# Optimization experiments

Measured on AMD Instinct MI355X. Metric: run time of the kernel, lower is better.

Reference implementation:

```python
"""Hybrid post-norm (DeepNorm) decoder trunk, DEPTH layers, causal.

Each layer (Conformer-style macaron with DeepNorm post-LayerNorm):
  x <- LN(alpha*x + 0.5*SwiGLU_1(x))
  x <- LN(alpha*x + HybridMixer(x))
  x <- LN(alpha*x + 0.5*SwiGLU_2(x))
HybridMixer: one combined input projection whose columns are partitioned among
three parallel head groups reading the same (already normalised) stream:
  A  Conformer conv module   (256 channels: GLU -> causal depthwise conv k=31 -> LN -> swish)
  B  forgetting attention    (4 heads x 64, cumulative log-forget-gate logit bias, no rotary)
  C  dilated sliding-window  (8 heads x 64, rotary, (window,dilation) in (128,1),(512,4),(2048,16),
                              branches merged by their softmax denominators)
Group outputs are concatenated (256+256+512 = D_MODEL) into one output projection.
Input x: (BATCH, SEQ, D_MODEL) float32. Output: (BATCH, SEQ, D_MODEL).
"""
import jax, jax.numpy as jnp
from jax import lax
import numpy as np

D_MODEL = 1024
BATCH = 4
SEQ = 4096
DEPTH = 2

HEAD_DIM = 64
CONV_CH = D_MODEL // 4
FOX_HEADS = (D_MODEL // 4) // HEAD_DIM
DIL_HEADS = (D_MODEL // 2) // HEAD_DIM
FOX_W = FOX_HEADS * HEAD_DIM
DIL_W = DIL_HEADS * HEAD_DIM
CONV_K = 31
DIL_CONFIGS = ((128, 1), (512, 4), (2048, 16))
BLK = 128
ROPE_THETA = 10000.0
D_FF = 2816
ALPHA = (2 * DEPTH) ** 0.25
BETA = (8 * DEPTH) ** -0.25
LN_EPS = 1e-5
FORGET_BIAS_CENTER = 3.0
IN_WIDTHS = (CONV_CH, CONV_CH, FOX_W, FOX_W, FOX_W, FOX_HEADS, DIL_W, DIL_W, DIL_W)
IN_COLS = sum(IN_WIDTHS)
SPLIT_POINTS = tuple(int(v) for v in np.cumsum(IN_WIDTHS)[:-1])


def layer_norm(x, g, b):
    xf = x.astype(jnp.float32)
    mu = jnp.mean(xf, axis=-1, keepdims=True)
    var = jnp.mean(jnp.square(xf - mu), axis=-1, keepdims=True)
    return ((xf - mu) * lax.rsqrt(var + LN_EPS)).astype(x.dtype) * g + b


def swiglu_ffn(x, w_in, w_out):
    gate, up = jnp.split(x @ w_in, 2, axis=-1)
    return (jax.nn.silu(gate) * up) @ w_out


def rope(t, positions):
    inv = 1.0 / (ROPE_THETA ** (jnp.arange(0, HEAD_DIM, 2, dtype=jnp.float32) / HEAD_DIM))
    ang = positions.astype(jnp.float32)[:, None] * inv[None, :]
    ang = jnp.concatenate([ang, ang], axis=-1)
    cos = jnp.cos(ang).astype(t.dtype)
    sin = jnp.sin(ang).astype(t.dtype)
    t1, t2 = jnp.split(t, 2, axis=-1)
    return t * cos + jnp.concatenate([-t2, t1], axis=-1) * sin


def conv_module(val, gate, conv_w, conv_b, g, b):
    u = val * jax.nn.sigmoid(gate)
    u = lax.conv_general_dilated(
        u, conv_w[:, None, :].astype(u.dtype), window_strides=(1,),
        padding=[(CONV_K - 1, 0)], dimension_numbers=('NWC', 'WIO', 'NWC'),
        feature_group_count=CONV_CH) + conv_b
    return jax.nn.silu(layer_norm(u, g, b))


def forgetting_attention(q, k, v, f_logit, f_bias):
    bsz, nh, s_len, dh = q.shape
    log_f = jax.nn.log_sigmoid((f_logit + f_bias).astype(jnp.float32))
    cum = jnp.cumsum(log_f, axis=1).transpose(0, 2, 1)
    nq = s_len // BLK
    qb = q.reshape(bsz, nh, nq, BLK, dh).transpose(2, 0, 1, 3, 4)
    cb = cum.reshape(bsz, nh, nq, BLK).transpose(2, 0, 1, 3)
    kpos = jnp.arange(s_len)
    scale = HEAD_DIM ** -0.5

    def block(args):
        qi, ci, start = args
        s = jnp.einsum('bhqe,bhke->bhqk', qi, k).astype(jnp.float32) * scale
        s = s + (ci[..., :, None] - cum[..., None, :])
        qpos = start + jnp.arange(BLK)
        s = jnp.where(kpos[None, :] <= qpos[:, None], s, -jnp.inf)
        p = jax.nn.softmax(s, axis=-1)
        return jnp.einsum('bhqk,bhke->bhqe', p.astype(v.dtype), v)

    out = lax.map(block, (qb, cb, jnp.arange(nq) * BLK))
    return out.transpose(1, 2, 0, 3, 4).reshape(bsz, nh, s_len, dh)


def dilated_branch(q, k, v, window, dilation):
    bsz, nh, s_len, dh = q.shape
    span = window // dilation
    seg = dilation * BLK
    s_pad = -(-s_len // seg) * seg
    m_len = s_pad // dilation
    nb = m_len // BLK

    def to_sub(t):
        t = jnp.pad(t, ((0, 0), (0, 0), (0, s_pad - s_len), (0, 0)))
        t = t.reshape(bsz, nh, m_len, dilation, dh).transpose(0, 1, 3, 2, 4)
        return t.reshape(bsz, nh, dilation, nb, BLK, dh)

    def with_prev(t):
        prev = jnp.pad(t, ((0, 0), (0, 0), (0, 0), (1, 0), (0, 0), (0, 0)))[:, :, :, :-1]
        return jnp.concatenate([prev, t], axis=4)

    qs = to_sub(q)
    kw = with_prev(to_sub(k))
    vw = with_prev(to_sub(v))
    s = jnp.einsum('bhrnqe,bhrnke->bhrnqk', qs, kw).astype(jnp.float32)
    qm = jnp.arange(nb)[:, None, None] * BLK + jnp.arange(BLK)[None, :, None]
    km = jnp.arange(nb)[:, None, None] * BLK + jnp.arange(2 * BLK)[None, None, :] - BLK
    dist = qm - km
    valid = (km >= 0) & (dist >= 0) & (dist <= span)
    s = jnp.where(valid, s, -jnp.inf)
    mx = jnp.max(s, axis=-1, keepdims=True)
    p = jnp.exp(s - mx)
    den = jnp.sum(p, axis=-1, keepdims=True)
    o = jnp.einsum('bhrnqk,bhrnke->bhrnqe', (p / den).astype(v.dtype), vw)
    lse = (mx + jnp.log(den))[..., 0]
    o = o.reshape(bsz, nh, dilation, m_len, dh).transpose(0, 1, 3, 2, 4)
    o = o.reshape(bsz, nh, s_pad, dh)[:, :, :s_len]
    lse = lse.reshape(bsz, nh, dilation, m_len).transpose(0, 1, 3, 2)
    lse = lse.reshape(bsz, nh, s_pad)[:, :, :s_len]
    return o, lse


def dilated_attention(q, k, v):
    branches = [dilated_branch(q, k, v, w, d) for w, d in DIL_CONFIGS]
    outs = jnp.stack([o for o, _ in branches], axis=0)
    lses = jnp.stack([l for _, l in branches], axis=0)
    wts = jax.nn.softmax(lses, axis=0)
    return jnp.einsum('nbhs,nbhse->bhse', wts.astype(outs.dtype), outs)


def hybrid_mixer(x, w_in, w_o, f_bias, conv_w, conv_b, conv_g, conv_beta, positions):
    bsz, s_len, _ = x.shape
    proj = x @ w_in
    a_val, a_gate, bq, bk, bv, bf, cq, ck, cv = jnp.split(proj, SPLIT_POINTS, axis=-1)

    def heads(t, nh):
        return t.reshape(bsz, s_len, nh, HEAD_DIM).transpose(0, 2, 1, 3)

    def merge(t):
        return t.transpose(0, 2, 1, 3).reshape(bsz, s_len, -1)

    y_a = conv_module(a_val, a_gate, conv_w, conv_b, conv_g, conv_beta)
    y_b = forgetting_attention(heads(bq, FOX_HEADS), heads(bk, FOX_HEADS),
                               heads(bv, FOX_HEADS), bf, f_bias)
    qc = rope(heads(cq, DIL_HEADS), positions) * (HEAD_DIM ** -0.5)
    kc = rope(heads(ck, DIL_HEADS), positions)
    y_c = dilated_attention(qc, kc, heads(cv, DIL_HEADS))
    y = jnp.concatenate([y_a, merge(y_b), merge(y_c)], axis=-1)
    return y @ w_o


def setup_inputs(seed: int = 0) -> dict:
    key = jax.random.key(seed)
    ks = jax.random.split(key, 12)
    f32 = jnp.float32
    x = jax.random.normal(ks[0], (BATCH, SEQ, D_MODEL), f32)
    w_in = jax.random.normal(ks[1], (DEPTH, D_MODEL, IN_COLS), f32) * D_MODEL ** -0.5
    w_o = jax.random.normal(ks[2], (DEPTH, D_MODEL, D_MODEL), f32) * (D_MODEL ** -0.5) * BETA
    forget_bias = FORGET_BIAS_CENTER + 0.5 * jax.random.normal(ks[3], (DEPTH, FOX_HEADS), f32)
    conv_w = jax.random.normal(ks[4], (DEPTH, CONV_K, CONV_CH), f32) * CONV_K ** -0.5
    conv_b = 0.02 * jax.random.normal(ks[5], (DEPTH, CONV_CH), f32)
    conv_ln_g = 1.0 + 0.02 * jax.random.normal(ks[6], (DEPTH, CONV_CH), f32)
    conv_ln_b = 0.02 * jax.random.normal(ks[7], (DEPTH, CONV_CH), f32)
    ffn_w_in = jax.random.normal(ks[8], (DEPTH, 2, D_MODEL, 2 * D_FF), f32) * D_MODEL ** -0.5
    ffn_w_out = jax.random.normal(ks[9], (DEPTH, 2, D_FF, D_MODEL), f32) * (D_FF ** -0.5) * BETA
    ln_g = 1.0 + 0.02 * jax.random.normal(ks[10], (DEPTH, 3, D_MODEL), f32)
    ln_b = 0.02 * jax.random.normal(ks[11], (DEPTH, 3, D_MODEL), f32)
    return {"x": x, "w_in": w_in, "w_o": w_o, "forget_bias": forget_bias,
            "conv_w": conv_w, "conv_b": conv_b, "conv_ln_g": conv_ln_g,
            "conv_ln_b": conv_ln_b, "ffn_w_in": ffn_w_in, "ffn_w_out": ffn_w_out,
            "ln_g": ln_g, "ln_b": ln_b}


def reference(x, w_in, w_o, forget_bias, conv_w, conv_b, conv_ln_g, conv_ln_b,
              ffn_w_in, ffn_w_out, ln_g, ln_b):
    positions = jnp.arange(x.shape[1])
    h = x
    for l in range(DEPTH):
        h = layer_norm(ALPHA * h + 0.5 * swiglu_ffn(h, ffn_w_in[l, 0], ffn_w_out[l, 0]),
                       ln_g[l, 0], ln_b[l, 0])
        h = layer_norm(ALPHA * h + hybrid_mixer(h, w_in[l], w_o[l], forget_bias[l], conv_w[l],
                                                conv_b[l], conv_ln_g[l], conv_ln_b[l], positions),
                       ln_g[l, 1], ln_b[l, 1])
        h = layer_norm(ALPHA * h + 0.5 * swiglu_ffn(h, ffn_w_in[l, 1], ffn_w_out[l, 1]),
                       ln_g[l, 2], ln_b[l, 2])
    return h
```

## Files before the change

### kernel.hip

```cpp
#include <hip/hip_runtime.h>
#include <hip/hip_cooperative_groups.h>
#include <cstdio>
#include <cstdint>
#include <cmath>
namespace cg = cooperative_groups;
namespace pg8 {
#define PG8_LAS __attribute__((address_space(3)))
typedef unsigned short bf16_t;
typedef short bf16x8 __attribute__((ext_vector_type(8)));
typedef float f32x4 __attribute__((ext_vector_type(4)));
typedef unsigned u32x4 __attribute__((ext_vector_type(4)));
constexpr int BM = 256, BK = 64, HALF = 128, HTB = HALF * BK * 2  , STAGE_BYTES = 8 * HTB, NXCD = 8, WGM = 8;

__host__ __device__ __forceinline__ int lds_byte(int r, int c) { const int st = (r >> 4) * 2 + (c >> 5), rr = r & 15, cc = c & 31, ob = rr * 64 + cc * 2; return st * 1024 + (ob ^ (((ob >> 9) & 1) << 5)); }
__host__ __device__ __forceinline__ void stage_rc(int b, int& R, int& C) { const int st = b / 1024, sb = b % 1024, swz = sb ^ (((sb >> 9) & 1) << 5); R = (st >> 1) * 16 + swz / 64; C = (st & 1) * 32 + (swz % 64) / 2; }
__host__ __device__ __forceinline__ int perm32(int rho) { const int n = rho >> 4, i = rho & 15; return 8 * (i >> 2) + 4 * n + (i & 3); }

struct Unit { int pm, pn; };
struct Gemm { const bf16_t* A; const bf16_t* Bt; int M, N, K; };

struct StaticOrder {
    int nM, nN, nwg, G, c;
    __host__ __device__ void init(int M, int N, int G_, int c_) { nM = M / BM; nN = N / BM; nwg = nM * nN; G = G_; c = c_; }
    __host__ __device__ bool next(int i, Unit& u) const {
// ... 66 lines not shown
        const char* nA = has_next ? (const char*)g.A + (size_t)nxt.pm * tstep : cA; const char* nB = has_next ? (const char*)g.Bt + (size_t)nxt.pn * tstep : cB;
        for (int t = 0; t < nt; t += 2) {
            const bool last = (t == nt - 2);
            const char* a1 = cA + (size_t)(t + 1) * kstep;
            const char* a2 = last ? nA : cA + (size_t)(t + 2) * kstep; const char* b2 = last ? nB : cB + (size_t)(t + 2) * kstep;
            const char* a3 = a2 + kstep; const char* b3 = b2 + kstep;
            if (last && has_next) S.a_ready(nxt);
            if constexpr (SP2) {
            PG8_LDB(B0, 0, 0); PG8_LDB(B1, 0, 1); PG8_SCHED; PG8_LDA(At, 0, 0); PG8_STAGE(PG8_SA(1, 1), a1 + hstep, voffA);
            PG8_WAIT_V(8); PG8_WAIT_L(0); PG8_BAR; PG8_MMA(0, 0, At, B0); PG8_MMA(0, 1, At, B1); PG8_BAR; PG8_SCHED;
            PG8_LDA(At, 0, 1); PG8_STAGE(PG8_SB(0, 0), b2, voffB); PG8_STAGE(PG8_SB(0, 1), b2 + hstep, voffB); PG8_STAGE(PG8_SA(0, 0), a2, voffA);
            PG8_WAIT_V(8); PG8_WAIT_L(0); PG8_BAR; PG8_MMA(1, 0, At, B0); PG8_MMA(1, 1, At, B1); PG8_BAR; PG8_SCHED;
            PG8_LDB(B0, 1, 0); PG8_LDB(B1, 1, 1); PG8_SCHED; PG8_LDA(At, 1, 0); PG8_STAGE(PG8_SA(0, 1), a2 + hstep, voffA);
            PG8_WAIT_V(8); PG8_WAIT_L(0); PG8_BAR; PG8_MMA(0, 0, At, B0); PG8_MMA(0, 1, At, B1); PG8_BAR; PG8_SCHED;
            PG8_LDA(At, 1, 1); PG8_STAGE(PG8_SB(1, 0), b3, voffB); PG8_STAGE(PG8_SB(1, 1), b3 + hstep, voffB); PG8_STAGE(PG8_SA(1, 0), a3, voffA);
            PG8_WAIT_V(8); PG8_WAIT_L(0); PG8_BAR; PG8_MMA(1, 0, At, B0); PG8_MMA(1, 1, At, B1); PG8_BAR; PG8_SCHED;
            } else {
            PG8_LDB(B0, 0, 0); PG8_SCHED; PG8_LDA(At, 0, 0); PG8_STAGE(PG8_SA(1, 1), a1 + hstep, voffA);
            PG8_WAIT_L(8); PG8_BAR; PG8_WAIT_L(0); PG8_MMA(0, 0, At, B0); PG8_BAR; PG8_SCHED;
            PG8_LDB(B1, 0, 1); PG8_STAGE(PG8_SB(0, 0), b2, voffB);
            PG8_BAR; PG8_WAIT_L(0); PG8_MMA(0, 1, At, B1); PG8_BAR;
            PG8_LDA(At, 0, 1); PG8_STAGE(PG8_SA(0, 0), a2, voffA);
            PG8_BAR; PG8_WAIT_L(0); PG8_MMA(1, 0, At, B0); PG8_BAR; PG8_SCHED;
            PG8_STAGE(PG8_SB(0, 1), b2 + hstep, voffB);
            PG8_WAIT_V(6); PG8_BAR; PG8_MMA(1, 1, At, B1); PG8_BAR;
            PG8_LDB(B0, 1, 0); PG8_SCHED; PG8_LDA(At, 1, 0); PG8_STAGE(PG8_SA(0, 1), a2 + hstep, voffA);
            PG8_WAIT_L(8); PG8_BAR; PG8_WAIT_L(0); PG8_MMA(0, 0, At, B0); PG8_BAR; PG8_SCHED;
            PG8_LDB(B1, 1, 1); PG8_STAGE(PG8_SB(1, 0), b3, voffB);
            PG8_BAR; PG8_WAIT_L(0); PG8_MMA(0, 1, At, B1); PG8_BAR;
            PG8_LDA(At, 1, 1); PG8_STAGE(PG8_SA(1, 0), a3, voffA);
            PG8_BAR; PG8_WAIT_L(0); PG8_MMA(1, 0, At, B0); PG8_BAR; PG8_SCHED;
            PG8_STAGE(PG8_SB(1, 1), b3 + hstep, voffB);
            PG8_WAIT_V(6); PG8_BAR; PG8_MMA(1, 1, At, B1); PG8_BAR;
            }
        }
        if constexpr (ALIGN_EPI) { if (wr == 0) PG8_BAR; }
        if constexpr (!Epi::AFTER_DRAIN) { E(acc, cur, wr, wc, fr, fq); S.done(cur); }
        if (!has_next) break;
#pragma unroll
        for (int a = 0; a < 2; ++a)
#pragma unroll
            for (int b = 0; b < 2; ++b)
#pragma unroll
                for (int m = 0; m < 4; ++m)
#pragma unroll
                    for (int n = 0; n < 2; ++n) acc[a][b][m][n] = (f32x4){0.f, 0.f, 0.f, 0.f};
        cur = nxt; cA = nA; cB = nB; ++ui;
        if constexpr (ALIGN_EPI) { if (wr == 1) PG8_BAR; }
    }
    PG8_WAIT_V(0);
    if constexpr (!ALIGN_EPI) { if (wr == 0) PG8_BAR; }
    PG8_BAR;
    if constexpr (Epi::AFTER_DRAIN) { E.fused(acc, cur, wr, wc, fr, fq, lds, wid, lane); S.done(cur); }
#undef PG8_SA
#undef PG8_SB
#undef PG8_STAGE
#undef PG8_LDA
#undef PG8_LDB
#undef PG8_MMA
#undef PG8_WAIT_V
#undef PG8_WAIT_L
#undef PG8_BAR
#undef PG8_SCHED
}
}

#define LAS __attribute__((address_space(3)))
typedef unsigned short bf16;
typedef short bf16x8 __attribute__((ext_vector_type(8)));
typedef short s16x4 __attribute__((ext_vector_type(4)));
typedef float f32x4 __attribute__((ext_vector_type(4)));
typedef float f32x16 __attribute__((ext_vector_type(16)));
typedef unsigned u32x4 __attribute__((ext_vector_type(4)));
typedef unsigned u32x2 __attribute__((ext_vector_type(2)));
typedef float f32x2_t __attribute__((ext_vector_type(2)));
typedef __bf16 bf16x2_t __attribute__((ext_vector_type(2)));

constexpr int NB = 4, SEQ = 4096, DM = 1024, MTOK = NB * SEQ, DFF = 2816, NPROJ = 2816, INCOLS = 2820;
constexpr float ALPHA = 1.41421356237309515f, LN_EPS = 1e-5f, LOG2E = 1.4426950408889634f;
constexpr size_t MiB = 1u << 20;
constexpr size_t WS_CTL = 0, WS_ROPE = 1 * MiB, WS_W1T = 2 * MiB, WS_W2T = 46 * MiB, WS_WINT = 68 * MiB, WS_WOT = 79 * MiB, WS_HB = 83 * MiB, WS_LGF = 115 * MiB,
                 WS_ACT = 116 * MiB, WS_AV = 116 * MiB, WS_AG = 124 * MiB, WS_BQ = 132 * MiB, WS_BK = 140 * MiB, WS_BVT = 148 * MiB, WS_CQ = 156 * MiB, WS_CK = 172 * MiB,
                 WS_CVT1 = 188 * MiB, WS_CVT4 = 204 * MiB, WS_CVT16 = 220 * MiB, WS_YCAT = 236 * MiB, WS_END = 268 * MiB;
constexpr int LDS_BYTES = 147456, LDS_MISC = 135168;
constexpr int NTHR = 512;
constexpr int CW_BAR = 4096;
#define XCD_BAR_WORDS 3456

__device__ __forceinline__ unsigned cvtpk(float lo, float hi) { f32x2_t v = {lo, hi}; bf16x2_t b = __builtin_convertvector(v, bf16x2_t); return __builtin_bit_cast(unsigned, b); }
__device__ __forceinline__ unsigned short f2bf(float f) { return (unsigned short)(cvtpk(f, 0.f) & 0xffffu); }
__device__ __forceinline__ float bf2f(unsigned short b) { return __builtin_bit_cast(float, (unsigned)b << 16); }
__device__ __forceinline__ float wave_sum(float v) {
#pragma unroll
    for (int o = 1; o < 64; o <<= 1) v += __shfl_xor(v, o);
    return v;
}
__device__ __forceinline__ float silu_f(float g) { return g * __builtin_amdgcn_rcpf(1.f + __expf(-g)); }
__device__ __forceinline__ float sigmoid_f(float g) { return __builtin_amdgcn_rcpf(1.f + __expf(-g)); }

struct EpiSwiGLU {
    static constexpr bool PERM = true, AFTER_DRAIN = false;
    bf16* O;
    __device__ __forceinline__ void operator()(const pg8::f32x4 (&acc)[2][2][4][2], const pg8::Unit& u, int wr, int wc, int fr, int fq) const {
        const int row0 = u.pm * 256 + wr * 64 + fr, col0 = u.pn * 128 + wc * 32 + 8 * fq;
#pragma unroll
        for (int ai = 0; ai < 2; ++ai)
#pragma unroll
            for (int m = 0; m < 4; ++m) {
                const pg8::f32x4 g0 = acc[ai][0][m][0], g1 = acc[ai][0][m][1], u0 = acc[ai][1][m][0], u1 = acc[ai][1][m][1];
                u32x4 w;
                w.x = pg8::cvt_pk_bf16(silu_f(g0[0]) * u0[0], silu_f(g0[1]) * u0[1]); w.y = pg8::cvt_pk_bf16(silu_f(g0[2]) * u0[2], silu_f(g0[3]) * u0[3]);
                w.z = pg8::cvt_pk_bf16(silu_f(g1[0]) * u1[0], silu_f(g1[1]) * u1[1]); w.w = pg8::cvt_pk_bf16(silu_f(g1[2]) * u1[2], silu_f(g1[3]) * u1[3]);
                *(u32x4*)(O + (size_t)(row0 + ai * 128 + m * 16) * DFF + col0) = w;
            }
    }
};
struct EpiResid {
    static constexpr bool PERM = true, AFTER_DRAIN = false;
    const float* res; float* out; float scale;
    __device__ __forceinline__ void operator()(const pg8::f32x4 (&acc)[2][2][4][2], const pg8::Unit& u, int wr, int wc, int fr, int fq) const {
        const int row0 = u.pm * 256 + wr * 64 + fr, col0 = u.pn * 256 + wc * 32 + 8 * fq;
#pragma unroll
        for (int ai = 0; ai < 2; ++ai)
#pragma unroll
            for (int m = 0; m < 4; ++m)
#pragma unroll
                for (int bj = 0; bj < 2; ++bj) {
                    const size_t off = (size_t)(row0 + ai * 128 + m * 16) * DM + col0 + bj * 128;
                    const f32x4 r0 = *(const f32x4*)(res + off), r1 = *(const f32x4*)(res + off + 4);
                    f32x4 o0, o1;
#pragma unroll
                    for (int e = 0; e < 4; ++e) { o0[e] = ALPHA * r0[e] + scale * acc[ai][bj][m][0][e]; o1[e] = ALPHA * r1[e] + scale * acc[ai][bj][m][1][e]; }
                    *(f32x4*)(out + off) = o0; *(f32x4*)(out + off + 4) = o1;
                }
    }
};
struct EpiProj {
    static constexpr bool PERM = true, AFTER_DRAIN = false;
    bf16 *AV, *AG, *BQ, *BK, *BVT, *CQ, *CK, *CVT1, *CVT4, *CVT16; const float* rope;
    __device__ __forceinline__ void operator()(const pg8::f32x4 (&acc)[2][2][4][2], const pg8::Unit& u, int wr, int wc, int fr, int fq) const {
        const int pn = u.pn;
        const int rbase = u.pm * 256 + wr * 64;
        if (pn <= 3) {
#pragma unroll
            for (int ai = 0; ai < 2; ++ai)
#pragma unroll
                for (int m = 0; m < 4; ++m)
#pragma unroll
                    for (int bj = 0; bj < 2; ++bj) {
                        const int row = rbase + ai * 128 + m * 16 + fr, cl = bj * 128 + wc * 32 + 8 * fq;
                        const pg8::f32x4 v0 = acc[ai][bj][m][0], v1 = acc[ai][bj][m][1];
                        u32x4 w; w.x = pg8::cvt_pk_bf16(v0[0], v0[1]); w.y = pg8::cvt_pk_bf16(v0[2], v0[3]); w.z = pg8::cvt_pk_bf16(v1[0], v1[1]); w.w = pg8::cvt_pk_bf16(v1[2], v1[3]);
                        if (pn <= 1) { bf16* dst = (pn == 0 ? AV : AG) + (size_t)row * 256 + cl; *(u32x4*)dst = w; }
                        else { const int b = row >> 12, s = row & 4095, head = cl >> 6, dd = cl & 63;
                               bf16* dst = (pn == 2 ? BQ : BK) + ((size_t)((b * 4 + head) * 4096 + s)) * 64 + dd; *(u32x4*)dst = w; }
                    }
        } else if (pn == 4) {
#pragma unroll
            for (int ai = 0; ai < 2; ++ai)
#pragma unroll
                for (int m = 0; m < 4; ++m)
#pragma unroll
                    for (int bj = 0; bj < 2; ++bj) {
                        const int row = rbase + ai * 128 + m * 16 + fr, cl = bj * 128 + wc * 32 + 8 * fq;
                        const int b = row >> 12, s = row & 4095, head = cl >> 6, dd = cl & 63;
                        bf16* dst = BVT + ((size_t)((b * 4 + head) * 64 + dd)) * 4096 + s;
#pragma unroll
// ... 239 lines not shown
#pragma unroll
    for (int s2 = 0; s2 < 2; ++s2) {
        const bf16x8 p0 = pack8(st0, s2), p1 = pack8(st1, s2);
#pragma unroll
        for (int ds = 0; ds < 2; ++ds) {
            const LAS unsigned char* vr = Vb + (32 * ds + r) * KV_PITCH;
            const s16x4 lo0 = *(const LAS s16x4*)(vr + (16 * s2 + 4 * h) * 2), hi0 = *(const LAS s16x4*)(vr + (16 * s2 + 8 + 4 * h) * 2);
            const s16x4 lo1 = *(const LAS s16x4*)(vr + (32 + 16 * s2 + 4 * h) * 2), hi1 = *(const LAS s16x4*)(vr + (32 + 16 * s2 + 8 + 4 * h) * 2);
            const bf16x8 va0 = __builtin_shufflevector(lo0, hi0, 0, 1, 2, 3, 4, 5, 6, 7), va1 = __builtin_shufflevector(lo1, hi1, 0, 1, 2, 3, 4, 5, 6, 7);
            if (ds == 0) { o0 = MFMA32(va0, p0, o0); o0 = MFMA32(va1, p1, o0); } else { o1 = MFMA32(va0, p0, o1); o1 = MFMA32(va1, p1, o1); }
        }
    }
}

__device__ __forceinline__ void fox_unit(LAS unsigned char* lds, int b, int head, int qb, const bf16* __restrict__ BQ, const bf16* __restrict__ BK, const bf16* __restrict__ BVT,
                                         const float* __restrict__ lgf, bf16* YCAT) {
    int tid_ = threadIdx.x; asm volatile("" : "+v"(tid_));
    const int tid = tid_, lane = tid & 63, wid = tid >> 6, r = lane & 31, h = lane >> 5;
    const int q0 = qb * 256, kend = q0 + 256, ntiles = kend / 64, bh = b * 4 + head;
    LAS float* cum = (LAS float*)(lds + FCUM_OFF); LAS float* scr = (LAS float*)(lds + FSCR_OFF);
    {
        const float* lf = lgf + (size_t)bh * 4096;
        float v[8];
        if (8 * tid < kend) { const f32x4 a0 = *(const f32x4*)(lf + 8 * tid), a1 = *(const f32x4*)(lf + 8 * tid + 4); v[0] = a0[0]; v[1] = a0[1]; v[2] = a0[2]; v[3] = a0[3]; v[4] = a1[0]; v[5] = a1[1]; v[6] = a1[2]; v[7] = a1[3]; }
        else {
#pragma unroll
            for (int j = 0; j < 8; ++j) v[j] = 0.f; }
#pragma unroll
        for (int j = 1; j < 8; ++j) v[j] += v[j - 1];
        const float total = v[7]; float t = total;
#pragma unroll
        for (int o = 1; o < 64; o <<= 1) { const float n = __shfl_up(t, o); if (lane >= o) t += n; }
        if (lane == 63) scr[wid] = t;
        __syncthreads();
        float woff = 0.f;
        for (int w = 0; w < wid; ++w) woff += scr[w];
        const float base = woff + t - total;
#pragma unroll
        for (int j = 0; j < 8; ++j) cum[8 * tid + j] = (base + v[j]) * LOG2E;
    }
    __syncthreads();
    const int qrow = q0 + 32 * wid + r;
    bf16x8 qf[4];
    { const bf16* qp = BQ + ((size_t)bh * 4096 + qrow) * 64 + 8 * h;
#pragma unroll
      for (int ks = 0; ks < 4; ++ks) qf[ks] = *(const bf16x8*)(qp + 16 * ks); }
    const float cq2 = cum[qrow];
    const int my_last = (q0 + 32 * wid + 31) >> 6;
    f32x16 o0, o1;
#pragma unroll
    for (int i = 0; i < 16; ++i) { o0[i] = 0.f; o1[i] = 0.f; }
    float m_run = -INFINITY, l_run = 0.f;
    const int srow = tid >> 3, sch = tid & 7;
    const bf16* kg = BK + ((size_t)bh * 4096 + srow) * 64 + sch * 8;
    const bf16* vg = BVT + ((size_t)bh * 64 + srow) * 4096 + sch * 8;
    const int soff = srow * KV_PITCH + sch * 16;
    u32x4 kreg = *(const u32x4*)(kg + (size_t)(ntiles - 1) * 4096), vreg = *(const u32x4*)(vg + (ntiles - 1) * 64);
    *(LAS u32x4*)(lds + FK_OFF + soff) = kreg; *(LAS u32x4*)(lds + FV_OFF + soff) = vreg;
    __syncthreads();
    int buf = 0;
    for (int kt = ntiles - 1; kt >= 0; --kt) {
        if (kt > 0) { kreg = *(const u32x4*)(kg + (size_t)(kt - 1) * 4096); vreg = *(const u32x4*)(vg + (kt - 1) * 64); }
        if (kt <= my_last) {
            LAS unsigned char* Kb = lds + FK_OFF + buf * 9216; LAS unsigned char* Vb = lds + FV_OFF + buf * 9216;
            const int kbase = kt * 64;
            if ((kbase + 63) > (q0 + 32 * wid)) fox_tile<true>(Kb, Vb, cum + kbase, qf, cq2, kbase, qrow, r, h, o0, o1, m_run, l_run);
            else fox_tile<false>(Kb, Vb, cum + kbase, qf, cq2, kbase, qrow, r, h, o0, o1, m_run, l_run);
        }
        if (kt > 0) { *(LAS u32x4*)(lds + FK_OFF + (buf ^ 1) * 9216 + soff) = kreg; *(LAS u32x4*)(lds + FV_OFF + (buf ^ 1) * 9216 + soff) = vreg; }
        __syncthreads();
        buf ^= 1;
    }
    const float lt = l_run + __shfl_xor(l_run, 32), inv = 1.0f / lt;
    bf16* yo = YCAT + ((size_t)(b * 4096 + qrow)) * DM + 256 + head * 64 + 4 * h;
#pragma unroll
    for (int gq = 0; gq < 4; ++gq) {
        u32x2 w0, w1;
        w0.x = cvtpk(o0[4 * gq] * inv, o0[4 * gq + 1] * inv); w0.y = cvtpk(o0[4 * gq + 2] * inv, o0[4 * gq + 3] * inv);
        w1.x = cvtpk(o1[4 * gq] * inv, o1[4 * gq + 1] * inv); w1.y = cvtpk(o1[4 * gq + 2] * inv, o1[4 * gq + 3] * inv);
        *(u32x2*)(yo + 8 * gq) = w0; *(u32x2*)(yo + 32 + 8 * gq) = w1;
    }
}

constexpr int DO_OFF = 0, DM_OFF = 131072, DL_OFF = 133120;
__device__ __forceinline__ int dswz(int p) { return (p & ~31) | ((p ^ (p >> 4)) & 31); }

struct DilFrag { bf16x8 ka[4]; bf16x8 va[2][2]; };
__device__ __forceinline__ void dil_load(DilFrag& f, const bf16* __restrict__ CKh, const bf16* __restrict__ VT, int msk, int lgd, int res, int nsubidx, int r, int h) {
    int pos = ((msk + r) << lgd) + res; pos = pos < 0 ? 0 : (pos > 4095 ? 4095 : pos);
    const bf16* kp = CKh + (size_t)pos * 64 + 8 * h;
#pragma unroll
    for (int ks = 0; ks < 4; ++ks) f.ka[ks] = *(const bf16x8*)(kp + 16 * ks);
#pragma unroll
    for (int s2 = 0; s2 < 2; ++s2) {
        int c0 = msk + 16 * s2 + 4 * h, c1 = c0 + 8;
        c0 = (c0 < 0 || c0 >= nsubidx) ? 0 : c0; c1 = (c1 < 0 || c1 >= nsubidx) ? 0 : c1;
#pragma unroll
        for (int ds = 0; ds < 2; ++ds) {
            const bf16* vp = VT + (size_t)(32 * ds + r) * 4096;
            const s16x4 lo = *(const s16x4*)(vp + c0), hi = *(const s16x4*)(vp + c1);
            f.va[s2][ds] = __builtin_shufflevector(lo, hi, 0, 1, 2, 3, 4, 5, 6, 7);
        }
    }
}
template <int MODE>
__device__ __forceinline__ void dil_tile(const DilFrag& f, const bf16x8 (&qf)[4], int r, int h, f32x16& o0, f32x16& o1, float& m_run, float& l_run) {
    f32x16 st;
#pragma unroll
    for (int i = 0; i < 16; ++i) st[i] = 0.f;
#pragma unroll
    for (int ks = 0; ks < 4; ++ks) st = MFMA32(f.ka[ks], qf[ks], st);
    if (MODE != 0) {
#pragma unroll
        for (int i = 0; i < 16; ++i) {
            const int cr = (i & 3) + 8 * (i >> 2) + 4 * h;
            const bool valid = (MODE == 1) ? (cr <= r) : (cr >= r);
            st[i] = valid ? st[i] : -INFINITY;
        }
    }
    softmax_step(st, o0, o1, m_run, l_run);
#pragma unroll
    for (int s2 = 0; s2 < 2; ++s2) {
        const bf16x8 p = pack8(st, s2);
        o0 = MFMA32(f.va[s2][0], p, o0); o1 = MFMA32(f.va[s2][1], p, o1);
    }
}

__device__ __forceinline__ void dil_unit(LAS unsigned char* lds, int b, int head, int blk, const bf16* __restrict__ CQ, const bf16* __restrict__ CK, const bf16* __restrict__ CVT1,
                                         const bf16* __restrict__ CVT4, const bf16* __restrict__ CVT16, bf16* YCAT) {
    int tid_ = threadIdx.x; asm volatile("" : "+v"(tid_));
    const int tid = tid_, lane = tid & 63, wid = tid >> 6, r = lane & 31, h = lane >> 5;
    const int t0 = blk * 512, bh = b * 8 + head;
    LAS float* OL = (LAS float*)(lds + DO_OFF); LAS float* ML = (LAS float*)(lds + DM_OFF); LAS float* LL = (LAS float*)(lds + DL_OFF);
    const bf16* CKh = CK + (size_t)bh * 4096 * 64;
    for (int bi = 0; bi < 3; ++bi) {
        const int lgd = 4 - 2 * bi, d = 1 << lgd, nsubidx = 4096 >> lgd;
        const bf16* VTb = (bi == 0 ? CVT16 : bi == 1 ? CVT4 : CVT1) + (size_t)bh * 64 * 4096;
        for (int gi = 0; gi < 2; ++gi) {
            const int g = 2 * wid + gi, res = g & (d - 1), mb = g >> lgd;
            const int mq0 = (t0 >> lgd) + 32 * mb, ms0 = mq0 - 128;
            const int pos = ((mq0 + r) << lgd) + res, posl = pos - t0;
            const bf16* VT = VTb + (size_t)res * nsubidx;
            bf16x8 qf[4];
            { const bf16* qp = CQ + ((size_t)bh * 4096 + pos) * 64 + 8 * h;
#pragma unroll
              for (int ks = 0; ks < 4; ++ks) qf[ks] = *(const bf16x8*)(qp + 16 * ks); }
            f32x16 o0, o1;
#pragma unroll
            for (int i = 0; i < 16; ++i) { o0[i] = 0.f; o1[i] = 0.f; }
            float m_run = -INFINITY, l_run = 0.f;
            DilFrag fa, fb;
            dil_load(fa, CKh, VT, ms0 + 128, lgd, res, nsubidx, r, h);
            dil_load(fb, CKh, VT, ms0 + 96, lgd, res, nsubidx, r, h);
            dil_tile<1>(fa, qf, r, h, o0, o1, m_run, l_run);
            dil_load(fa, CKh, VT, ms0 + 64, lgd, res, nsubidx, r, h);
            if (ms0 + 96 >= 0) dil_tile<0>(fb, qf, r, h, o0, o1, m_run, l_run);
            dil_load(fb, CKh, VT, ms0 + 32, lgd, res, nsubidx, r, h);
            if (ms0 + 64 >= 0) dil_tile<0>(fa, qf, r, h, o0, o1, m_run, l_run);
            dil_load(fa, CKh, VT, ms0, lgd, res, nsubidx, r, h);
            if (ms0 + 32 >= 0) dil_tile<0>(fb, qf, r, h, o0, o1, m_run, l_run);
            if (ms0 >= 0) dil_tile<2>(fa, qf, r, h, o0, o1, m_run, l_run);
            const float lt = l_run + __shfl_xor(l_run, 32);
            const int sidx = dswz(posl);
            if (bi == 0) {
                ML[posl] = m_run; LL[posl] = lt;
#pragma unroll
                for (int i = 0; i < 16; ++i) { const int dd = (i & 3) + 8 * (i >> 2) + 4 * h; OL[dd * 512 + sidx] = o0[i]; OL[(32 + dd) * 512 + sidx] = o1[i]; }
            } else {
                const float m_old = ML[posl], l_old = LL[posl];
                const float m_new = fmaxf(m_old, m_run), a_old = ex2(m_old - m_new), a_new = ex2(m_run - m_new);
                const float l_new = l_old * a_old + lt * a_new;
                if (bi == 1) {
                    ML[posl] = m_new; LL[posl] = l_new;
#pragma unroll
                    for (int i = 0; i < 16; ++i) { const int dd = (i & 3) + 8 * (i >> 2) + 4 * h;
                        OL[dd * 512 + sidx] = OL[dd * 512 + sidx] * a_old + o0[i] * a_new; OL[(32 + dd) * 512 + sidx] = OL[(32 + dd) * 512 + sidx] * a_old + o1[i] * a_new; }
                } else {
                    const float inv = 1.0f / l_new, s_old = a_old * inv, s_new = a_new * inv;
#pragma unroll
                    for (int i = 0; i < 16; ++i) { const int dd = (i & 3) + 8 * (i >> 2) + 4 * h;
                        o0[i] = OL[dd * 512 + sidx] * s_old + o0[i] * s_new; o1[i] = OL[(32 + dd) * 512 + sidx] * s_old + o1[i] * s_new; }
                    bf16* yo = YCAT + ((size_t)(b * 4096 + pos)) * DM + 512 + head * 64 + 4 * h;
#pragma unroll
                    for (int gq = 0; gq < 4; ++gq) {
                        u32x2 w0, w1;
                        w0.x = cvtpk(o0[4 * gq], o0[4 * gq + 1]); w0.y = cvtpk(o0[4 * gq + 2], o0[4 * gq + 3]);
                        w1.x = cvtpk(o1[4 * gq], o1[4 * gq + 1]); w1.y = cvtpk(o1[4 * gq + 2], o1[4 * gq + 3]);
                        *(u32x2*)(yo + 8 * gq) = w0; *(u32x2*)(yo + 32 + 8 * gq) = w1;
                    }
                }
            }
        }
        __syncthreads();
    }
}

__device__ __forceinline__ void conv_unit(LAS unsigned char* lds, int b, int tile, const bf16* __restrict__ AV, const bf16* __restrict__ AG, const float* __restrict__ cw,
                                          const float* __restrict__ cb, const float* __restrict__ cg_, const float* __restrict__ cbeta, bf16* YCAT) {
    int tid_ = threadIdx.x; asm volatile("" : "+v"(tid_));
    const int tid = tid_, lane = tid & 63, wid = tid >> 6;
    const int t0 = tile * 32;
    LAS float* u = (LAS float*)lds;
    LAS float* co = (LAS float*)(lds + 63488);
    for (int c = tid; c < 62 * 32; c += NTHR) {
        const int tt = c >> 5, ch = (c & 31) * 8, t = t0 - 30 + tt;
        float uv[8];
        if (t >= 0) {
            const size_t off = ((size_t)(b * 4096 + t)) * 256 + ch;
            const u32x4 vv = *(const u32x4*)(AV + off), gg = *(const u32x4*)(AG + off);
#pragma unroll
            for (int j = 0; j < 4; ++j) {
                const unsigned vw = vv[j], gw = gg[j];
                const float v0 = __builtin_bit_cast(float, vw << 16), v1 = __builtin_bit_cast(float, vw & 0xffff0000u);
                const float g0 = __builtin_bit_cast(float, gw << 16), g1 = __builtin_bit_cast(float, gw & 0xffff0000u);
                uv[2 * j] = v0 * sigmoid_f(g0); uv[2 * j + 1] = v1 * sigmoid_f(g1);
            }
        } else {
#pragma unroll
            for (int j = 0; j < 8; ++j) uv[j] = 0.f;
        }
        *(LAS f32x4*)(u + tt * 256 + ch) = (f32x4){uv[0], uv[1], uv[2], uv[3]};
        *(LAS f32x4*)(u + tt * 256 + ch + 4) = (f32x4){uv[4], uv[5], uv[6], uv[7]};
    }
    const int ch = tid & 255, half = tid >> 8;
    float w[31];
#pragma unroll
    for (int k = 0; k < 31; ++k) w[k] = cw[k * 256 + ch];
    const float bias = cb[ch];
    __syncthreads();
    for (int j = 0; j < 16; ++j) {
        const int tl = half * 16 + j;
        float acc = bias;
#pragma unroll
        for (int k = 0; k < 31; ++k) acc += w[k] * u[(tl + k) * 256 + ch];
        co[tl * 256 + ch] = acc;
    }
    __syncthreads();
    const f32x4 gv = *(const f32x4*)(cg_ + 4 * lane), bv = *(const f32x4*)(cbeta + 4 * lane);
#pragma unroll
    for (int j = 0; j < 4; ++j) {
        const int tl = wid * 4 + j;
        f32x4 v = *(const LAS f32x4*)(co + tl * 256 + 4 * lane);
        const float mean = wave_sum((v[0] + v[1]) + (v[2] + v[3])) * (1.f / 256.f);
        v = v - mean;
        const float var = wave_sum((v[0] * v[0] + v[1] * v[1]) + (v[2] * v[2] + v[3] * v[3])) * (1.f / 256.f);
        const float rstd = 1.0f / sqrtf(var + LN_EPS);
        float o[4];
#pragma unroll
        for (int e = 0; e < 4; ++e) o[e] = silu_f(v[e] * rstd * gv[e] + bv[e]);
        u32x2 wv; wv.x = cvtpk(o[0], o[1]); wv.y = cvtpk(o[2], o[3]);
        *(u32x2*)(YCAT + ((size_t)(b * 4096 + t0 + tl)) * DM + 4 * lane) = wv;
    }
    __syncthreads();
}

#define XB_TMO      128
#define XB_XCNT(j)  (256  + 64 * (j))
#define XB_XSUB(j)  (1280 + 64 * (j))
#define XB_XGEN(j)  (2304 + 64 * (j))
#define XB_TOP      3328
#define XB_TOPGEN   3392
#define XCD_BAR_WORDS 3456
#define XB_SPIN_CAP (1u << 18)

__device__ __forceinline__ unsigned xb_ld(unsigned* p)              { return __hip_atomic_load(p, __ATOMIC_RELAXED, __HIP_MEMORY_SCOPE_AGENT); }
__device__ __forceinline__ unsigned xb_add(unsigned* p, unsigned v) { return __hip_atomic_fetch_add(p, v, __ATOMIC_RELAXED, __HIP_MEMORY_SCOPE_AGENT); }
__device__ __forceinline__ unsigned xb_xcc_id() { return (unsigned)__builtin_amdgcn_s_getreg((3 << 11) | 20) & 0xFu; }
#define XB_SPIN(cond, bar) do { unsigned _sp = 0; while (cond) { __builtin_amdgcn_s_sleep(1); \
    if ((++_sp & 255u) == 0u) { if (xb_ld(&(bar)[XB_TMO])) break; if (_sp > XB_SPIN_CAP) { atomicAdd(&(bar)[XB_TMO], 1u); break; } } } } while (0)

struct XcdBarrier {
    unsigned* bar; unsigned x;
    volatile LAS unsigned* st;
};

__device__ __forceinline__ XcdBarrier xcd_barrier_post(unsigned* bar, volatile LAS unsigned* st) {
    XcdBarrier b; b.bar = bar; b.x = xb_xcc_id(); b.st = st;
    if (threadIdx.x == 0) (void)xb_add(&bar[XB_XCNT(b.x)], 1u);
    return b;
}
__device__ __forceinline__ void xcd_barrier_complete(unsigned* bar, unsigned x, unsigned& nloc, unsigned& nx) {
    const unsigned G = gridDim.x * gridDim.y * gridDim.z;
    unsigned sum, cnt, mine, sp = 0u;
    for (;;) {
        sum = 0u; cnt = 0u; mine = 0u;
#pragma unroll
        for (unsigned j = 0; j < 16; ++j) { const unsigned c = xb_ld(&bar[XB_XCNT(j)]); sum += c; cnt += (c > 0u) ? 1u : 0u; mine = (j == x) ? c : mine; }
        if (sum == G) break;
        __builtin_amdgcn_s_sleep(1);
        if ((++sp & 255u) == 0u) { if (xb_ld(&bar[XB_TMO])) break; if (sp > XB_SPIN_CAP) { atomicAdd(&bar[XB_TMO], 1u); break; } }
    }
    nloc = mine > 0u ? mine : 1u; nx = cnt > 0u ? cnt : 1u;
}

__device__ __forceinline__ void xcd_barrier(const XcdBarrier& b) {
    asm volatile("s_waitcnt vmcnt(0)" ::: "memory");
    __syncthreads();
    if (threadIdx.x == 0) {
        unsigned* bar = b.bar;
        __builtin_amdgcn_s_waitcnt(0);
        unsigned nloc = b.st[0], nx = b.st[1];
        if (nloc == 0u) { xcd_barrier_complete(bar, b.x, nloc, nx); b.st[0] = nloc; b.st[1] = nx; }
        const unsigned old = xb_add(&bar[XB_XSUB(b.x)], 1u);
        const unsigned gen = old / nloc;
        if (old + 1u == (gen + 1u) * nloc) {
            __builtin_amdgcn_fence(__ATOMIC_RELEASE, "agent");
            asm volatile("s_waitcnt vmcnt(0)" ::: "memory");
            const unsigned og = xb_add(&bar[XB_TOP], 1u);
            const unsigned tg = og / nx;
            if (og + 1u == (tg + 1u) * nx) xb_add(&bar[XB_TOPGEN], 1u);
            else XB_SPIN(xb_ld(&bar[XB_TOPGEN]) == tg, bar);
            __builtin_amdgcn_fence(__ATOMIC_ACQUIRE, "agent");
            xb_add(&bar[XB_XGEN(b.x)], 1u);
            asm volatile("s_waitcnt vmcnt(0)" ::: "memory");
        } else {
            XB_SPIN(xb_ld(&bar[XB_XGEN(b.x)]) == gen, bar);
            __builtin_amdgcn_fence(__ATOMIC_ACQUIRE, "agent");
            asm volatile("s_waitcnt vmcnt(0)" ::: "memory");
// ... 142 lines not shown
```

Measured before the change: 2.121 ms.

## Stage dilated K/V tiles through per-wave LDS and store partials in bf16

The dilated sliding-window attention now loads each K/V tile with coalesced global reads into registers, writes them to a per-wave LDS staging area, and reads MFMA fragments from LDS. Previously each lane gathered its fragments straight from global memory. Tiles whose masks are all invalid are skipped through nested conditionals. Cross-branch partial outputs are held in LDS as packed bf16 instead of fp32, which halves that buffer and frees room for the staging area, at some cost in precision between branches. The conv module also preloads its 46-sample window into registers once, so each output no longer re-reads 31 LDS values.

```diff
diff --git a/kernel.hip b/kernel.hip
--- a/kernel.hip
+++ b/kernel.hip
@@ -172,7 +172,7 @@
 constexpr size_t WS_CTL = 0, WS_ROPE = 1 * MiB, WS_W1T = 2 * MiB, WS_W2T = 46 * MiB, WS_WINT = 68 * MiB, WS_WOT = 79 * MiB, WS_HB = 83 * MiB, WS_LGF = 115 * MiB,
                  WS_ACT = 116 * MiB, WS_AV = 116 * MiB, WS_AG = 124 * MiB, WS_BQ = 132 * MiB, WS_BK = 140 * MiB, WS_BVT = 148 * MiB, WS_CQ = 156 * MiB, WS_CK = 172 * MiB,
                  WS_CVT1 = 188 * MiB, WS_CVT4 = 204 * MiB, WS_CVT16 = 220 * MiB, WS_YCAT = 236 * MiB, WS_END = 268 * MiB;
-constexpr int LDS_BYTES = 147456, LDS_MISC = 135168;
+constexpr int LDS_BYTES = 147456, LDS_MISC = 143360;
 constexpr int NTHR = 512;
 constexpr int CW_BAR = 4096;
 #define XCD_BAR_WORDS 3456
@@ -578,34 +578,36 @@
     }
 }
 
-constexpr int DO_OFF = 0, DM_OFF = 131072, DL_OFF = 133120;
+constexpr int DO_OFF = 0, DM_OFF = 65536, DL_OFF = 67584, DST_OFF = 69632, DST_WAVE = 9216, DK_PITCH = 144, DV_PITCH = 72, DV_OFF = 4608;
 __device__ __forceinline__ int dswz(int p) { return (p & ~31) | ((p ^ (p >> 4)) & 31); }
 
-struct DilFrag { bf16x8 ka[4]; bf16x8 va[2][2]; };
-__device__ __forceinline__ void dil_load(DilFrag& f, const bf16* __restrict__ CKh, const bf16* __restrict__ VT, int msk, int lgd, int res, int nsubidx, int r, int h) {
-    int pos = ((msk + r) << lgd) + res; pos = pos < 0 ? 0 : (pos > 4095 ? 4095 : pos);
-    const bf16* kp = CKh + (size_t)pos * 64 + 8 * h;
-#pragma unroll
-    for (int ks = 0; ks < 4; ++ks) f.ka[ks] = *(const bf16x8*)(kp + 16 * ks);
-#pragma unroll
-    for (int s2 = 0; s2 < 2; ++s2) {
-        int c0 = msk + 16 * s2 + 4 * h, c1 = c0 + 8;
-        c0 = (c0 < 0 || c0 >= nsubidx) ? 0 : c0; c1 = (c1 < 0 || c1 >= nsubidx) ? 0 : c1;
-#pragma unroll
-        for (int ds = 0; ds < 2; ++ds) {
-            const bf16* vp = VT + (size_t)(32 * ds + r) * 4096;
-            const s16x4 lo = *(const s16x4*)(vp + c0), hi = *(const s16x4*)(vp + c1);
-            f.va[s2][ds] = __builtin_shufflevector(lo, hi, 0, 1, 2, 3, 4, 5, 6, 7);
-        }
+struct DilStage { u32x4 k[4]; u32x4 v[4]; };
+__device__ __forceinline__ void dil_gload(DilStage& s, const bf16* __restrict__ CKh, const bf16* __restrict__ VT, int msk, int lgd, int res, int nsubidx, int lane) {
+#pragma unroll
+    for (int i = 0; i < 4; ++i) {
+        int pos = ((msk + (lane >> 3) + 8 * i) << lgd) + res; pos = pos < 0 ? 0 : (pos > 4095 ? 4095 : pos);
+        s.k[i] = *(const u32x4*)(CKh + (size_t)pos * 64 + (lane & 7) * 8);
+    }
+    int c = msk + 8 * (lane & 3); c = (c < 0 || c >= nsubidx) ? 0 : c;
+#pragma unroll
+    for (int i = 0; i < 4; ++i) s.v[i] = *(const u32x4*)(VT + (size_t)((lane >> 2) + 16 * i) * 4096 + c);
+}
+__device__ __forceinline__ void dil_lstore(const DilStage& s, LAS unsigned char* st, int lane) {
+#pragma unroll
+    for (int i = 0; i < 4; ++i) *(LAS u32x4*)(st + ((lane >> 3) + 8 * i) * DK_PITCH + (lane & 7) * 16) = s.k[i];
+#pragma unroll
+    for (int i = 0; i < 4; ++i) {
+        LAS unsigned char* p = st + DV_OFF + ((lane >> 2) + 16 * i) * DV_PITCH + (lane & 3) * 16;
+        *(LAS u32x2*)p = (u32x2){s.v[i].x, s.v[i].y}; *(LAS u32x2*)(p + 8) = (u32x2){s.v[i].z, s.v[i].w};
     }
 }
 template <int MODE>
-__device__ __forceinline__ void dil_tile(const DilFrag& f, const bf16x8 (&qf)[4], int r, int h, f32x16& o0, f32x16& o1, float& m_run, float& l_run) {
+__device__ __forceinline__ void dil_tile(const LAS unsigned char* st_, const bf16x8 (&qf)[4], int r, int h, f32x16& o0, f32x16& o1, float& m_run, float& l_run) {
     f32x16 st;
 #pragma unroll
     for (int i = 0; i < 16; ++i) st[i] = 0.f;
 #pragma unroll
-    for (int ks = 0; ks < 4; ++ks) st = MFMA32(f.ka[ks], qf[ks], st);
+    for (int ks = 0; ks < 4; ++ks) { const bf16x8 ka = *(const LAS bf16x8*)(st_ + r * DK_PITCH + (16 * ks + 8 * h) * 2); st = MFMA32(ka, qf[ks], st); }
     if (MODE != 0) {
 #pragma unroll
         for (int i = 0; i < 16; ++i) {
@@ -618,7 +620,13 @@
 #pragma unroll
     for (int s2 = 0; s2 < 2; ++s2) {
         const bf16x8 p = pack8(st, s2);
-        o0 = MFMA32(f.va[s2][0], p, o0); o1 = MFMA32(f.va[s2][1], p, o1);
+#pragma unroll
+        for (int ds = 0; ds < 2; ++ds) {
+            const LAS unsigned char* vr = st_ + DV_OFF + (32 * ds + r) * DV_PITCH + (16 * s2 + 4 * h) * 2;
+            const s16x4 lo = *(const LAS s16x4*)vr, hi = *(const LAS s16x4*)(vr + 16);
+            const bf16x8 va = __builtin_shufflevector(lo, hi, 0, 1, 2, 3, 4, 5, 6, 7);
+            if (ds == 0) o0 = MFMA32(va, p, o0); else o1 = MFMA32(va, p, o1);
+        }
     }
 }
 
@@ -627,7 +635,8 @@
     int tid_ = threadIdx.x; asm volatile("" : "+v"(tid_));
     const int tid = tid_, lane = tid & 63, wid = tid >> 6, r = lane & 31, h = lane >> 5;
     const int t0 = blk * 512, bh = b * 8 + head;
-    LAS float* OL = (LAS float*)(lds + DO_OFF); LAS float* ML = (LAS float*)(lds + DM_OFF); LAS float* LL = (LAS float*)(lds + DL_OFF);
+    LAS unsigned* OL = (LAS unsigned*)(lds + DO_OFF); LAS float* ML = (LAS float*)(lds + DM_OFF); LAS float* LL = (LAS float*)(lds + DL_OFF);
+    LAS unsigned char* stg = lds + DST_OFF + wid * DST_WAVE;
     const bf16* CKh = CK + (size_t)bh * 4096 * 64;
     for (int bi = 0; bi < 3; ++bi) {
         const int lgd = 4 - 2 * bi, d = 1 << lgd, nsubidx = 4096 >> lgd;
@@ -637,6 +646,8 @@
             const int mq0 = (t0 >> lgd) + 32 * mb, ms0 = mq0 - 128;
             const int pos = ((mq0 + r) << lgd) + res, posl = pos - t0;
             const bf16* VT = VTb + (size_t)res * nsubidx;
+            DilStage sg;
+            dil_gload(sg, CKh, VT, ms0 + 128, lgd, res, nsubidx, lane);
             bf16x8 qf[4];
             { const bf16* qp = CQ + ((size_t)bh * 4096 + pos) * 64 + 8 * h;
 #pragma unroll
@@ -645,23 +656,32 @@
 #pragma unroll
             for (int i = 0; i < 16; ++i) { o0[i] = 0.f; o1[i] = 0.f; }
             float m_run = -INFINITY, l_run = 0.f;
-            DilFrag fa, fb;
-            dil_load(fa, CKh, VT, ms0 + 128, lgd, res, nsubidx, r, h);
-            dil_load(fb, CKh, VT, ms0 + 96, lgd, res, nsubidx, r, h);
-            dil_tile<1>(fa, qf, r, h, o0, o1, m_run, l_run);
-            dil_load(fa, CKh, VT, ms0 + 64, lgd, res, nsubidx, r, h);
-            if (ms0 + 96 >= 0) dil_tile<0>(fb, qf, r, h, o0, o1, m_run, l_run);
-            dil_load(fb, CKh, VT, ms0 + 32, lgd, res, nsubidx, r, h);
-            if (ms0 + 64 >= 0) dil_tile<0>(fa, qf, r, h, o0, o1, m_run, l_run);
-            dil_load(fa, CKh, VT, ms0, lgd, res, nsubidx, r, h);
-            if (ms0 + 32 >= 0) dil_tile<0>(fb, qf, r, h, o0, o1, m_run, l_run);
-            if (ms0 >= 0) dil_tile<2>(fa, qf, r, h, o0, o1, m_run, l_run);
+            dil_lstore(sg, stg, lane);
+            dil_gload(sg, CKh, VT, ms0 + 96, lgd, res, nsubidx, lane);
+            dil_tile<1>(stg, qf, r, h, o0, o1, m_run, l_run);
+            if (ms0 + 96 >= 0) {
+                dil_lstore(sg, stg, lane);
+                dil_gload(sg, CKh, VT, ms0 + 64, lgd, res, nsubidx, lane);
+                dil_tile<0>(stg, qf, r, h, o0, o1, m_run, l_run);
+                if (ms0 + 64 >= 0) {
+                    dil_lstore(sg, stg, lane);
+                    dil_gload(sg, CKh, VT, ms0 + 32, lgd, res, nsubidx, lane);
+                    dil_tile<0>(stg, qf, r, h, o0, o1, m_run, l_run);
+                    if (ms0 + 32 >= 0) {
+                        dil_lstore(sg, stg, lane);
+                        dil_gload(sg, CKh, VT, ms0, lgd, res, nsubidx, lane);
+                        dil_tile<0>(stg, qf, r, h, o0, o1, m_run, l_run);
+                        if (ms0 >= 0) { dil_lstore(sg, stg, lane); dil_tile<2>(stg, qf, r, h, o0, o1, m_run, l_run); }
+                    }
+                }
+            }
             const float lt = l_run + __shfl_xor(l_run, 32);
             const int sidx = dswz(posl);
             if (bi == 0) {
                 ML[posl] = m_run; LL[posl] = lt;
 #pragma unroll
-                for (int i = 0; i < 16; ++i) { const int dd = (i & 3) + 8 * (i >> 2) + 4 * h; OL[dd * 512 + sidx] = o0[i]; OL[(32 + dd) * 512 + sidx] = o1[i]; }
+                for (int k = 0; k < 8; ++k) { const int row = 4 * (k >> 1) + 2 * h + (k & 1);
+                    OL[row * 512 + sidx] = cvtpk(o0[2 * k], o0[2 * k + 1]); OL[(16 + row) * 512 + sidx] = cvtpk(o1[2 * k], o1[2 * k + 1]); }
             } else {
                 const float m_old = ML[posl], l_old = LL[posl];
                 const float m_new = fmaxf(m_old, m_run), a_old = ex2(m_old - m_new), a_new = ex2(m_run - m_new);
@@ -669,13 +689,17 @@
                 if (bi == 1) {
                     ML[posl] = m_new; LL[posl] = l_new;
 #pragma unroll
-                    for (int i = 0; i < 16; ++i) { const int dd = (i & 3) + 8 * (i >> 2) + 4 * h;
-                        OL[dd * 512 + sidx] = OL[dd * 512 + sidx] * a_old + o0[i] * a_new; OL[(32 + dd) * 512 + sidx] = OL[(32 + dd) * 512 + sidx] * a_old + o1[i] * a_new; }
+                    for (int k = 0; k < 8; ++k) { const int row = 4 * (k >> 1) + 2 * h + (k & 1);
+                        const unsigned w0 = OL[row * 512 + sidx], w1 = OL[(16 + row) * 512 + sidx];
+                        OL[row * 512 + sidx] = cvtpk(__builtin_bit_cast(float, w0 << 16) * a_old + o0[2 * k] * a_new, __builtin_bit_cast(float, w0 & 0xffff0000u) * a_old + o0[2 * k + 1] * a_new);
+                        OL[(16 + row) * 512 + sidx] = cvtpk(__builtin_bit_cast(float, w1 << 16) * a_old + o1[2 * k] * a_new, __builtin_bit_cast(float, w1 & 0xffff0000u) * a_old + o1[2 * k + 1] * a_new); }
                 } else {
                     const float inv = 1.0f / l_new, s_old = a_old * inv, s_new = a_new * inv;
 #pragma unroll
-                    for (int i = 0; i < 16; ++i) { const int dd = (i & 3) + 8 * (i >> 2) + 4 * h;
-                        o0[i] = OL[dd * 512 + sidx] * s_old + o0[i] * s_new; o1[i] = OL[(32 + dd) * 512 + sidx] * s_old + o1[i] * s_new; }
+                    for (int k = 0; k < 8; ++k) { const int row = 4 * (k >> 1) + 2 * h + (k & 1);
+                        const unsigned w0 = OL[row * 512 + sidx], w1 = OL[(16 + row) * 512 + sidx];
+                        o0[2 * k] = __builtin_bit_cast(float, w0 << 16) * s_old + o0[2 * k] * s_new; o0[2 * k + 1] = __builtin_bit_cast(float, w0 & 0xffff0000u) * s_old + o0[2 * k + 1] * s_new;
+                        o1[2 * k] = __builtin_bit_cast(float, w1 << 16) * s_old + o1[2 * k] * s_new; o1[2 * k + 1] = __builtin_bit_cast(float, w1 & 0xffff0000u) * s_old + o1[2 * k + 1] * s_new; }
                     bf16* yo = YCAT + ((size_t)(b * 4096 + pos)) * DM + 512 + head * 64 + 4 * h;
 #pragma unroll
                     for (int gq = 0; gq < 4; ++gq) {
@@ -724,12 +748,15 @@
     for (int k = 0; k < 31; ++k) w[k] = cw[k * 256 + ch];
     const float bias = cb[ch];
     __syncthreads();
+    float uu[46];
+#pragma unroll
+    for (int i = 0; i < 46; ++i) uu[i] = u[(half * 16 + i) * 256 + ch];
+#pragma unroll
     for (int j = 0; j < 16; ++j) {
-        const int tl = half * 16 + j;
         float acc = bias;
 #pragma unroll
-        for (int k = 0; k < 31; ++k) acc += w[k] * u[(tl + k) * 256 + ch];
-        co[tl * 256 + ch] = acc;
+        for (int k = 0; k < 31; ++k) acc += w[k] * uu[j + k];
+        co[(half * 16 + j) * 256 + ch] = acc;
     }
     __syncthreads();
     const f32x4 gv = *(const f32x4*)(cg_ + 4 * lane), bv = *(const f32x4*)(cbeta + 4 * lane);
```

New measurement: 1.973 ms. -7.0%, faster.
